# Performance work log

Measured on AMD Instinct MI355X. Metric: run time of the kernel, lower is better.

Reference implementation:

```python
import math
import jax
import jax.numpy as jnp
from jax import lax

D_MODEL = 1024
BATCH = 16
SEQ = 256
DEPTH = 4
DEC_BATCH = 8
DEC_SEQ = 2048
PAST_LEN = 512

GRID_W = 64
N_MIXERS = 3
N_LAYERS_A = (DEPTH + 2) // N_MIXERS
N_LAYERS_B = (DEPTH + 1) // N_MIXERS
N_LAYERS_C = DEPTH // N_MIXERS
D_FF = 4 * D_MODEL
N_MOD = 6
EPS = 1e-6
ROPE_THETA = 10000.0
Q_BLOCK = 128
H_A = 8
DK_A = 128
DV_A = 128
WK_A = H_A * DK_A
WV_A = H_A * DV_A
CONV_K = 3
CHUNK = 64
H_B = 8
Q_LORA = 384
KV_LORA = 256
NOPE_B = 128
ROPE_B = 64
V_B = 128
H_C = 8
KVH_C = 2
HD_C = 128


def rms_norm(x, g):
    xf = x.astype(jnp.float32)
    y = xf * lax.rsqrt(jnp.mean(xf * xf, axis=-1, keepdims=True) + EPS)
    return (y * g.astype(jnp.float32)).astype(x.dtype)


def l2_norm(x):
    xf = x.astype(jnp.float32)
    return (xf * lax.rsqrt(jnp.sum(xf * xf, axis=-1, keepdims=True) + EPS)).astype(x.dtype)


def adaln(cond, w_mod, b_mod):
    m = jax.nn.silu(cond) @ w_mod + b_mod
    return jnp.split(m[:, None, :], N_MOD, axis=-1)


def modulated_norm(x, g, shift, scale):
    return rms_norm(x, g) * (1 + scale) + shift


def sq_relu_mlp(h, w_in, w_out):
    return jnp.square(jax.nn.relu(h @ w_in)) @ w_out


def grid_positions(rows):
    row = jnp.repeat(jnp.arange(rows, dtype=jnp.float32), GRID_W)
    col = jnp.tile(jnp.arange(GRID_W, dtype=jnp.float32), rows)
    return row, col


def rope_1d(x, pos):
    half = x.shape[-1] // 2
    freqs = ROPE_THETA ** (-jnp.arange(half, dtype=jnp.float32) / half)
    ang = pos[:, None] * freqs[None, :]
    cos = jnp.cos(ang)[None, :, None, :]
    sin = jnp.sin(ang)[None, :, None, :]
    x1 = x[..., :half].astype(jnp.float32)
    x2 = x[..., half:].astype(jnp.float32)
    return jnp.concatenate([x1 * cos - x2 * sin, x1 * sin + x2 * cos], axis=-1).astype(x.dtype)


def axial_rope(x, row_pos, col_pos):
    half = x.shape[-1] // 2
    return jnp.concatenate([rope_1d(x[..., :half], row_pos), rope_1d(x[..., half:], col_pos)], axis=-1)


def block_attention(q, k, v):
    b, sq, h, dk = q.shape
    hk, dv = k.shape[2], v.shape[-1]
    grp = h // hk
    scale = dk ** -0.5
    qb = jnp.moveaxis(q.reshape(b, sq // Q_BLOCK, Q_BLOCK, hk, grp, dk), 1, 0)

    def one_block(q_blk):
        s = jnp.einsum('bqkgd,bskd->bkgqs', q_blk, k, preferred_element_type=jnp.float32) * scale
        p = jax.nn.softmax(s, axis=-1).astype(v.dtype)
        return jnp.einsum('bkgqs,bskd->bqkgd', p, v)

    o = lax.map(one_block, qb)
    return jnp.moveaxis(o, 0, 1).reshape(b, sq, h, dv)


def centred_depthwise_conv(x, w):
    pad = (CONV_K - 1) // 2
    return lax.conv_general_dilated(x, w[:, None, :].astype(x.dtype), window_strides=(1,),
                                    padding=[(pad, pad)], dimension_numbers=('NWC', 'WIO', 'NWC'),
                                    feature_group_count=x.shape[-1])


def gated_delta_chunked(q, k, v, g, beta, s0):
    f32 = jnp.float32
    b, n_tok, h, _ = q.shape
    dv = v.shape[-1]
    n = n_tok // CHUNK

    def chunks(t):
        t = t.astype(f32).reshape((b, n, CHUNK, h) + t.shape[3:])
        return jnp.moveaxis(t, 3, 1)

    qc, kc, vc, gc, bc = map(chunks, (q, k, v, g, beta))
    gcum = jnp.cumsum(gc, axis=-1)
    idx = jnp.arange(CHUNK)
    incl = idx[:, None] >= idx[None, :]
    strict = idx[:, None] > idx[None, :]
    decay = jnp.exp(jnp.where(incl, gcum[..., :, None] - gcum[..., None, :], -jnp.inf))
    kb = kc * bc[..., None]
    a_mat = jnp.where(strict, jnp.einsum('bhncd,bhnmd->bhncm', kb, kc) * decay, 0.0)
    lower = a_mat + jnp.eye(CHUNK, dtype=f32)
    rhs = jnp.concatenate([vc * bc[..., None], kb * jnp.exp(gcum)[..., None]], axis=-1)
    sol = lax.linalg.triangular_solve(lower, rhs, left_side=True, lower=True, unit_diagonal=True)
    u, w = sol[..., :dv], sol[..., dv:]
    qk = jnp.einsum('bhncd,bhnmd->bhncm', qc, kc) * decay
    q_dec = qc * jnp.exp(gcum)[..., None]
    k_dec = kc * jnp.exp(gcum[..., -1:] - gcum)[..., None]
    g_tot = jnp.exp(gcum[..., -1])
    xs = tuple(jnp.moveaxis(t, 2, 0) for t in (u, w, qk, q_dec, k_dec, g_tot))

    def step(state, xs_i):
        u_i, w_i, qk_i, qd_i, kd_i, gt_i = xs_i
        v_new = u_i - jnp.einsum('bhcd,bhde->bhce', w_i, state)
        o_i = jnp.einsum('bhcd,bhde->bhce', qd_i, state) + jnp.einsum('bhcm,bhme->bhce', qk_i, v_new)
        state = state * gt_i[..., None, None] + jnp.einsum('bhcd,bhce->bhde', kd_i, v_new)
        return state, o_i

    s_fin, o = lax.scan(step, s0.astype(f32), xs)
    o = jnp.transpose(o, (1, 0, 3, 2, 4)).reshape(b, n_tok, h, dv)
    return o.astype(v.dtype), s_fin


def gdn_mixer(h, p, s0_fwd, s0_bwd):
    w_in, conv_w, a_log, dt_bias, out_norm, w_out = p
    b, s, _ = h.shape
    proj = h @ w_in
    n_qkv = 2 * WK_A + WV_A
    qkv = jax.nn.silu(centred_depthwise_conv(proj[..., :n_qkv], conv_w))
    z = proj[..., n_qkv:n_qkv + WV_A]
    gb = proj[..., n_qkv + WV_A:].astype(jnp.float32).reshape(b, s, 2, 2, H_A)
    q = l2_norm(qkv[..., :WK_A].reshape(b, s, H_A, DK_A)) * (DK_A ** -0.5)
    k = l2_norm(qkv[..., WK_A:2 * WK_A].reshape(b, s, H_A, DK_A))
    v = qkv[..., 2 * WK_A:].reshape(b, s, H_A, DV_A)
    g = -jnp.exp(a_log.astype(jnp.float32)) * jax.nn.softplus(gb[:, :, 0] + dt_bias.astype(jnp.float32))
    beta = jax.nn.sigmoid(gb[:, :, 1])
    o_f, s_f = gated_delta_chunked(q, k, v, g[:, :, 0], beta[:, :, 0], s0_fwd)
    rev = lambda t: jnp.flip(t, axis=1)
    o_b, s_b = gated_delta_chunked(rev(q), rev(k), rev(v), rev(g[:, :, 1]), rev(beta[:, :, 1]), s0_bwd)
    o = rms_norm(o_f + rev(o_b), out_norm) * jax.nn.silu(z).reshape(b, s, H_A, DV_A)
    return o.reshape(b, s, WV_A) @ w_out, s_f, s_b


def mla_project(h, p):
    w_down, q_lat_g, kv_lat_g, w_uq, w_ukv, qn_nope, qn_rope, kn_nope, kn_rope, w_out = p
    b, s, _ = h.shape
    proj = h @ w_down
    cq = rms_norm(proj[..., :Q_LORA], q_lat_g)
    ckv = rms_norm(proj[..., Q_LORA:Q_LORA + KV_LORA], kv_lat_g)
    k_rope = rms_norm(proj[..., Q_LORA + KV_LORA:], kn_rope)
    q = (cq @ w_uq).reshape(b, s, H_B, NOPE_B + ROPE_B)
    return rms_norm(q[..., :NOPE_B], qn_nope), rms_norm(q[..., NOPE_B:], qn_rope), ckv, k_rope


def mla_keys_values(ckv, k_rope, p):
    w_ukv, kn_nope = p[4], p[7]
    b, s, _ = ckv.shape
    kv = (ckv @ w_ukv).reshape(b, s, H_B, NOPE_B + V_B)
    k_nope = rms_norm(kv[..., :NOPE_B], kn_nope)
    k_rope_h = jnp.broadcast_to(k_rope[:, :, None, :], (b, s, H_B, ROPE_B))
    return jnp.concatenate([k_nope, k_rope_h], axis=-1), kv[..., NOPE_B:]


def mla_context(h, p):
    b, s, _ = h.shape
    q_nope, q_rope, ckv, k_rope = mla_project(h, p)
    k, v = mla_keys_values(ckv, k_rope, p)
    o = block_attention(jnp.concatenate([q_nope, q_rope], axis=-1), k, v)
    return o.reshape(b, s, H_B * V_B) @ p[9], ckv, k_rope


def mla_latent(h, ckv_ctx, krope_ctx, row_pos, col_pos, p):
    b, s, _ = h.shape
    q_nope, q_rope, ckv, k_rope = mla_project(h, p)
    q_rope = axial_rope(q_rope, row_pos, col_pos)
    k_rope = axial_rope(k_rope[:, :, None, :], row_pos, col_pos)[:, :, 0]
    k_lat, v_lat = mla_keys_values(ckv, k_rope, p)
    k_ctx, v_ctx = mla_keys_values(ckv_ctx, krope_ctx, p)
    o = block_attention(jnp.concatenate([q_nope, q_rope], axis=-1),
                        jnp.concatenate([k_ctx, k_lat], axis=1), jnp.concatenate([v_ctx, v_lat], axis=1))
    return o.reshape(b, s, H_B * V_B) @ p[9]


def gqa_project(h, p):
    w_in, q_g, k_g, _ = p
    b, s, _ = h.shape
    proj = h @ w_in
    q = rms_norm(proj[..., :H_C * HD_C].reshape(b, s, H_C, HD_C), q_g)
    k = rms_norm(proj[..., H_C * HD_C:(H_C + KVH_C) * HD_C].reshape(b, s, KVH_C, HD_C), k_g)
    v = proj[..., (H_C + KVH_C) * HD_C:].reshape(b, s, KVH_C, HD_C)
    return q, k, v


def gqa_context(h, p):
    b, s, _ = h.shape
    q, k, v = gqa_project(h, p)
    o = block_attention(q, k, v)
    return o.reshape(b, s, H_C * HD_C) @ p[3], k, v


def gqa_latent(h, k_ctx, v_ctx, row_pos, col_pos, p):
    b, s, _ = h.shape
    q, k, v = gqa_project(h, p)
    q = axial_rope(q, row_pos, col_pos)
    k = axial_rope(k, row_pos, col_pos)
    o = block_attention(q, jnp.concatenate([k_ctx, k], axis=1), jnp.concatenate([v_ctx, v], axis=1))
    return o.reshape(b, s, H_C * HD_C) @ p[3]


def setup_inputs(seed: int = 0) -> dict:
    key = jax.random.key(seed)
    keys = iter(jax.random.split(key, 64))
    f32 = jnp.float32
    d = D_MODEL

    def normal(shape, scale):
        return scale * jax.random.normal(next(keys), shape, f32)

    def gain(shape):
        return 1.0 + 0.05 * jax.random.normal(next(keys), shape, f32)

    a_log = jnp.log(jax.random.uniform(next(keys), (N_LAYERS_A, 2, H_A), f32, 1.0, 16.0))
    dt = jnp.exp(jax.random.uniform(next(keys), (N_LAYERS_A, 2, H_A), f32, math.log(1e-3), math.log(1e-1)))
    dt_bias = dt + jnp.log(-jnp.expm1(-dt))
    return {
        'x_prompt': normal((BATCH, SEQ, d), 1.0),
        'x_sample': normal((DEC_BATCH, DEC_SEQ, d), 1.0),
        'state_gdn_fwd': normal((DEC_BATCH, N_LAYERS_A, H_A, DK_A, DV_A), 0.2),
        'state_gdn_bwd': normal((DEC_BATCH, N_LAYERS_A, H_A, DK_A, DV_A), 0.2),
        'cache_mla_ckv': normal((DEC_BATCH, N_LAYERS_B, PAST_LEN, KV_LORA), 1.0),
        'cache_mla_krope': normal((DEC_BATCH, N_LAYERS_B, PAST_LEN, ROPE_B), 1.0),
        'cache_gqa_k': normal((DEC_BATCH, N_LAYERS_C, PAST_LEN, KVH_C, HD_C), 1.0),
        'cache_gqa_v': normal((DEC_BATCH, N_LAYERS_C, PAST_LEN, KVH_C, HD_C), 1.0),
        'c': normal((DEC_BATCH, d), 1.0),
        'c_ctx': normal((d,), 1.0),
        'norm_mix': gain((DEPTH, d)),
        'norm_mlp': gain((DEPTH, d)),
# ... rest of the reference not shown
```

## Files before the change

### kernel.hip

```cpp
#include <hip/hip_runtime.h>
#include <hip/hip_cooperative_groups.h>
#include <cstdio>
namespace cg = cooperative_groups;

typedef unsigned short u16;
typedef __attribute__((ext_vector_type(8))) short bf16x8;
typedef __attribute__((ext_vector_type(4))) short bf16x4;
typedef __attribute__((ext_vector_type(4))) float f32x4;
typedef __attribute__((ext_vector_type(4))) unsigned u32x4;
typedef __attribute__((ext_vector_type(2))) unsigned u32x2;

#define DI __device__ __forceinline__

constexpr int NTOK = 20480;
constexpr int NPROMPT = 4096;
constexpr float EPS = 1e-6f;

constexpr size_t WS_MODS = 0;
constexpr size_t MODS_BYTES = 4ull * 9 * 6144 * 4;
constexpr size_t WS_BAR = 917504;
constexpr size_t WS_ROPE = 1048576;
constexpr size_t WS_WMIX = 1114112;
constexpr size_t WS_WMLP = 14090240;
constexpr size_t WS_HBUF = 30867456;
constexpr size_t WS_OBUF = 72810496;
constexpr size_t WS_R    = 114753536;
constexpr size_t R_ABUF = 0;
constexpr size_t R_PROJ = 0;
constexpr size_t R_VBUF = 167772160;
constexpr size_t R_TBUF = 209715200;
constexpr size_t R_GBUF = 251658240;
constexpr size_t R_GCB  = 254279680;
constexpr size_t R_BETA = 255590400;
constexpr size_t R_EG   = 256901120;
constexpr size_t R_ED   = 258211840;
constexpr size_t R_DPROJ = 0;
constexpr size_t R_Q    = 0;
constexpr size_t R_CQ   = 62914560;
constexpr size_t R_CKV  = 78643200;
constexpr size_t R_KM   = 91226112;
constexpr size_t R_VTM  = 166723584;
constexpr size_t R_KG   = 41943040;
constexpr size_t R_VTG  = 54525952;
constexpr size_t WM_IN = 0;
constexpr size_t WM_OUT = 4325376;
constexpr size_t WM_UQ = 5373952;
constexpr size_t WM_UKV = 5963776;
constexpr size_t O_SF = 20971520, O_SB = 25165824, O_CKV = 29360128, O_KR = 30408704, O_GK = 30670848, O_GV = 31719424;

struct P {
  const float* in[36];
  float* out;
  char* ws;
};

typedef __attribute__((ext_vector_type(2))) float f32x2_t;
typedef __attribute__((ext_vector_type(2))) __bf16 bf16x2_t;
DI u16 f2bf(float x) { return __builtin_bit_cast(u16, (__bf16)x); }
DI float bf2f(u16 h) { return __uint_as_float(((unsigned)h) << 16); }
DI unsigned pack2(float a, float b) { f32x2_t v; v[0] = a; v[1] = b; return __builtin_bit_cast(unsigned, __builtin_convertvector(v, bf16x2_t)); }
DI float bflo(unsigned w) { return __uint_as_float(w << 16); }
DI float bfhi(unsigned w) { return __uint_as_float(w & 0xffff0000u); }
DI f32x4 mma(bf16x8 a, bf16x8 b, f32x4 c) { return __builtin_amdgcn_mfma_f32_16x16x32_bf16(a, b, c, 0, 0, 0); }
DI bf16x8 pack8(f32x4 a, f32x4 b) {
  u32x4 p; p[0] = pack2(a[0], a[1]); p[1] = pack2(a[2], a[3]); p[2] = pack2(b[0], b[1]); p[3] = pack2(b[2], b[3]);
  return __builtin_bit_cast(bf16x8, p);
}
DI bf16x8 ld8(const u16* p) { return *(const bf16x8*)p; }
DI bf16x8 ld44(const u16* p0, const u16* p1) {
  u32x2 a = *(const u32x2*)p0; u32x2 b = *(const u32x2*)p1;
  u32x4 r; r[0] = a[0]; r[1] = a[1]; r[2] = b[0]; r[3] = b[1];
  return __builtin_bit_cast(bf16x8, r);
}
typedef __attribute__((ext_vector_type(4))) short s16x4_t;
DI bf16x8 ldtr(const u16* p, int row4_off) {
  typedef __attribute__((address_space(3))) s16x4_t lds4_t;
  const s16x4_t lo = __builtin_amdgcn_ds_read_tr16_b64_v4i16((lds4_t*)p);
  const s16x4_t hi = __builtin_amdgcn_ds_read_tr16_b64_v4i16((lds4_t*)(p + row4_off));
  return __builtin_shufflevector(lo, hi, 0, 1, 2, 3, 4, 5, 6, 7);
}
DI void st4bf(u16* p, float a, float b, float c, float d) { u32x2 v; v[0] = pack2(a, b); v[1] = pack2(c, d); *(u32x2*)p = v; }
DI float wave_sum(float v) {
  v += __shfl_xor(v, 1); v += __shfl_xor(v, 2); v += __shfl_xor(v, 4); v += __shfl_xor(v, 8); v += __shfl_xor(v, 16); v += __shfl_xor(v, 32);
  return v;
}
DI float sum_g(float v) { v += __shfl_xor(v, 16); v += __shfl_xor(v, 32); return v; }
DI int opaque_tid() { int t = threadIdx.x; asm volatile("" : "+v"(t)); return t; }
DI int opaque_bid() { int t = __builtin_amdgcn_readfirstlane((int)blockIdx.x); asm volatile("" : "+s"(t)); return t; }
DI char* opaque_ptr(char* q) {
  unsigned lo = __builtin_amdgcn_readfirstlane((unsigned)(size_t)q), hi = __builtin_amdgcn_readfirstlane((unsigned)((size_t)q >> 32));
  asm volatile("" : "+s"(lo), "+s"(hi));
  typedef __attribute__((address_space(1))) char gchar_t;
  return (char*)(gchar_t*)(((size_t)hi << 32) | (size_t)lo);
}
template <class T> DI T* as_global(T* q) { typedef __attribute__((address_space(1))) T gT; return (T*)(gT*)q; }
#define GIN(i) as_global(p.in[i])
#define GOUT as_global(p.out)
DI int cond_of(int t) { return t < NPROMPT ? 0 : 1 + ((t - NPROMPT) >> 11); }
DI int kvrow_of_tok(int t) { return t < NPROMPT ? t : NPROMPT + ((t - NPROMPT) >> 11) * 2560 + 512 + ((t - NPROMPT) & 2047); }

template <int NI, class Epi>
DI void gemm_tile(const u16* __restrict__ A, int lda, const u16* __restrict__ Bt, int ldb, int K, int m0, int n0, u16* smem, Epi& epi) {
  constexpr int MI = 16 / NI;
  constexpr int WN = 8 / NI;
  const int tid = opaque_tid(), lane = tid & 63, wid = tid >> 6, l15 = lane & 15, g = lane >> 4;
  const int wm = wid / WN, wn = wid % WN;
  u16* sA = smem; u16* sB = smem + 128 * 64;
  f32x4 acc[MI][NI];
#pragma unroll
// ... 266 lines not shown
        for (int hh = 0; hh < 2; ++hh) {
          const int h = (nt - 8) * 2 + hh;
          float ss = 0.f;
#pragma unroll
          for (int ni = 0; ni < 4; ++ni)
#pragma unroll
            for (int j = 0; j < 4; ++j) ss += acc[mi][hh * 4 + ni][j] * acc[mi][hh * 4 + ni][j];
          ss = sum_g(ss);
          const float rs = rsqrtf(ss * (1.f / 64.f) + EPS);
#pragma unroll
          for (int ni = 0; ni < 4; ++ni) {
            const float4 gv = *(const float4*)(grope + ni * 16 + g * 4);
            acc[mi][hh * 4 + ni][0] *= rs * gv.x; acc[mi][hh * 4 + ni][1] *= rs * gv.y; acc[mi][hh * 4 + ni][2] *= rs * gv.z; acc[mi][hh * 4 + ni][3] *= rs * gv.w;
          }
          if (!prompt) rope64(&acc[mi][hh * 4], rowp, colp, g, cosT, sinT);
#pragma unroll
          for (int ni = 0; ni < 4; ++ni)
            st4bf(Q + (size_t)m * 1536 + h * 192 + 128 + ni * 16 + g * 4, acc[mi][hh * 4 + ni][0], acc[mi][hh * 4 + ni][1], acc[mi][hh * 4 + ni][2], acc[mi][hh * 4 + ni][3]);
        }
      }
    }
  }
};
struct EpiMlaUkv {
  u16* Kb; u16* Vt; const float* gnope;
  template <int MI, int NI> DI void run(f32x4 (&acc)[MI][NI], int mr, int nc, int l15, int g) {
    const int nt = nc >> 7, h = nt >> 1;
#pragma unroll
    for (int mi = 0; mi < MI; ++mi) {
      const int m = mr + mi * 16 + l15;
      if ((nt & 1) == 0) {
        float ss = 0.f;
#pragma unroll
        for (int ni = 0; ni < NI; ++ni)
#pragma unroll
          for (int j = 0; j < 4; ++j) ss += acc[mi][ni][j] * acc[mi][ni][j];
        ss = sum_g(ss);
        const float rs = rsqrtf(ss * (1.f / 128.f) + EPS);
#pragma unroll
        for (int ni = 0; ni < NI; ++ni) {
          const float4 gv = *(const float4*)(gnope + ni * 16 + g * 4);
          st4bf(Kb + (size_t)m * 1536 + h * 192 + ni * 16 + g * 4, acc[mi][ni][0] * rs * gv.x, acc[mi][ni][1] * rs * gv.y, acc[mi][ni][2] * rs * gv.z, acc[mi][ni][3] * rs * gv.w);
        }
      } else {
        size_t base; int kvlen, pos;
        if (m < NPROMPT) { base = (size_t)(m >> 8) * 256 * 1024; kvlen = 256; pos = m & 255; }
        else { const int r = m - NPROMPT; const int b = r / 2560; base = (size_t)(NPROMPT + b * 2560) * 1024; kvlen = 2560; pos = r - b * 2560; }
#pragma unroll
        for (int ni = 0; ni < NI; ++ni)
#pragma unroll
          for (int j = 0; j < 4; ++j) Vt[base + (size_t)(h * 128 + ni * 16 + g * 4 + j) * kvlen + pos] = f2bf(acc[mi][ni][j]);
      }
    }
  }
};

DI void convert_tile(const float* __restrict__ W, int K, int N, u16* __restrict__ Bt, int tile, int perm, float* sT) {
  const int nkt = K >> 6;
  const int kt = tile % nkt, nt = tile / nkt;
  const int k0 = kt * 64, n0 = nt * 128;
  const int tid = opaque_tid();
  __syncthreads();
  {
    const int n = tid & 127, kq = tid >> 7;
    int nd = n0 + n, ns = nd;
    if (perm == 1) { if (nd < 1024) ns = (nd >> 7) * 192 + (nd & 127); else { const int x = nd - 1024; ns = (x >> 6) * 192 + 128 + (x & 63); } }
    const bool ok = nd < N;
    float wv[32];
#pragma unroll
    for (int r = 0; r < 32; ++r) wv[r] = ok ? W[(size_t)(k0 + r * 2 + kq) * N + ns] : 0.f;
#pragma unroll
    for (int r = 0; r < 32; ++r) sT[(r * 2 + kq) * 129 + n] = wv[r];
  }
  __syncthreads();
  {
    const int n = tid >> 1, kq = (tid & 1) * 32;
    u16* dst = Bt + (size_t)(n0 + n) * K + k0 + kq;
#pragma unroll
    for (int q = 0; q < 4; ++q) {
      u32x4 a;
#pragma unroll
      for (int e = 0; e < 4; ++e) a[e] = pack2(sT[(kq + q * 8 + 2 * e) * 129 + n], sT[(kq + q * 8 + 2 * e + 1) * 129 + n]);
      *(u32x4*)(dst + q * 8) = a;
    }
  }
}

DI void norm_rows(const P& p, int layer, bool from_input, int item, const float* gnorm, int shift_idx, int scale_idx) {
  const int tidn = opaque_tid();
  char* const ws = opaque_ptr(as_global(p.ws));
  const int lane = tidn & 63, wid = tidn >> 6;
  const int t = item * 8 + wid * 2;
  const float* x = from_input ? (t < NPROMPT ? GIN(0) + (size_t)t * 1024 : GIN(1) + (size_t)(t - NPROMPT) * 1024) : GOUT + (size_t)t * 1024;
  const float* mods = (const float*)(ws + WS_MODS) + ((size_t)layer * 9 + cond_of(t)) * 6144;
  u16* h = (u16*)(ws + WS_HBUF) + (size_t)t * 1024;
  float4 v[2][4]; float ss0 = 0.f, ss1 = 0.f;
#pragma unroll
  for (int e = 0; e < 4; ++e) { v[0][e] = *(const float4*)(x + e * 256 + lane * 4); v[1][e] = *(const float4*)(x + 1024 + e * 256 + lane * 4); }
#pragma unroll
  for (int e = 0; e < 4; ++e) {
    ss0 += v[0][e].x * v[0][e].x + v[0][e].y * v[0][e].y + v[0][e].z * v[0][e].z + v[0][e].w * v[0][e].w;
    ss1 += v[1][e].x * v[1][e].x + v[1][e].y * v[1][e].y + v[1][e].z * v[1][e].z + v[1][e].w * v[1][e].w;
  }
  ss0 = wave_sum(ss0); ss1 = wave_sum(ss1);
  const float rs0 = rsqrtf(ss0 * (1.f / 1024.f) + EPS), rs1 = rsqrtf(ss1 * (1.f / 1024.f) + EPS);
#pragma unroll
  for (int e = 0; e < 4; ++e) {
    const int c = e * 256 + lane * 4;
    const float4 gv = *(const float4*)(gnorm + c);
    const float4 sc = *(const float4*)(mods + scale_idx * 1024 + c);
    const float4 sh = *(const float4*)(mods + shift_idx * 1024 + c);
    const float m0 = gv.x * (1.f + sc.x), m1 = gv.y * (1.f + sc.y), m2 = gv.z * (1.f + sc.z), m3 = gv.w * (1.f + sc.w);
    st4bf(h + c, v[0][e].x * rs0 * m0 + sh.x, v[0][e].y * rs0 * m1 + sh.y, v[0][e].z * rs0 * m2 + sh.z, v[0][e].w * rs0 * m3 + sh.w);
    st4bf(h + 1024 + c, v[1][e].x * rs1 * m0 + sh.x, v[1][e].y * rs1 * m1 + sh.y, v[1][e].z * rs1 * m2 + sh.z, v[1][e].w * rs1 * m3 + sh.w);
  }
}

template <int DK, int HK>
DI void attn_phase(const u16* __restrict__ Q, const u16* __restrict__ Kb, const u16* __restrict__ Vt, u16* __restrict__ obuf, char* smem_raw) {
  const int bid = opaque_bid();
  constexpr int KS = DK / 32, KSTR = DK, QSTR = 8 * DK, KROW = HK * DK, GRP = 8 / HK;
  constexpr int CPR = DK / 8;
  constexpr int KCH = 64 * CPR / 256;
  u16* sK = (u16*)smem_raw;
  u16* sV = sK + 64 * KSTR;
  const int tid = opaque_tid(), lane = tid & 63, wid = tid >> 6, l15 = lane & 15, g = lane >> 4;
  const float sc = rsqrtf((float)DK) * 1.4426950408889634f;
  for (int item = bid; item < 1280; item += gridDim.x) {
    int qb, h, kvlen, tokbase, kvbase;
    if (item < 1024) { const int b = item >> 7, rem = item & 127; h = rem & 7; qb = rem >> 3; kvlen = 2560; tokbase = NPROMPT + b * 2048; kvbase = NPROMPT + b * 2560; }
    else { const int it2 = item - 1024; const int b = it2 >> 4, rem = it2 & 15; h = rem & 7; qb = rem >> 3; kvlen = 256; tokbase = b * 256; kvbase = b * 256; }
    const int kvh = h / GRP;
    const u16* Kp = Kb + (size_t)kvbase * KROW + kvh * DK;
    const u16* Vp = Vt + (size_t)kvbase * (HK * 128) + (size_t)kvh * 128 * kvlen;
    const int qrow0 = tokbase + qb * 128 + wid * 32;
    bf16x8 qf[2][KS];
#pragma unroll
    for (int qi = 0; qi < 2; ++qi)
#pragma unroll
      for (int ks = 0; ks < KS; ++ks) qf[qi][ks] = ld8(Q + (size_t)(qrow0 + qi * 16 + l15) * QSTR + h * DK + ks * 32 + g * 8);
    f32x4 ot[2][8];
#pragma unroll
    for (int qi = 0; qi < 2; ++qi)
#pragma unroll
      for (int dj = 0; dj < 8; ++dj) { ot[qi][dj][0] = 0.f; ot[qi][dj][1] = 0.f; ot[qi][dj][2] = 0.f; ot[qi][dj][3] = 0.f; }
    float mrun[2] = {-1e30f, -1e30f}, lrun[2] = {0.f, 0.f};
    const int ntiles = kvlen >> 6;
    const unsigned toffK = (unsigned)((tid >> 3) * KROW + (tid & 7) * 8), toffV = (unsigned)((tid >> 3) * kvlen + (tid & 7) * 8);
    const int kx = tid >> 3;
    const int kperm = ((kx >> 2) & 1) * 16 + (kx >> 3) * 4 + (kx & 3);
    const int kswz = (CPR == 16) ? (kperm & 15) : ((kperm >> 1) & 7);
    const int ldsoffK = kperm * KSTR;
    const int ldsoffV = (tid >> 3) * 64 + (((tid & 7) ^ (((tid >> 3) >> 1) & 7)) * 8);
    u32x4 rk[KCH], rv[4];
#pragma unroll
    for (int i = 0; i < KCH; ++i) { const int rh = i & 1, cgp = i >> 1; rk[i] = *(const u32x4*)(Kp + (size_t)(rh * 32 * KROW + cgp * 64) + toffK); }
#pragma unroll
    for (int i = 0; i < 4; ++i) rv[i] = *(const u32x4*)(Vp + (size_t)i * 32 * kvlen + toffV);
    for (int kt = 0; kt < ntiles; ++kt) {
      const u16* Kt = Kp + (size_t)(kt + 1) * 64 * KROW;
      const u16* Vtp = Vp + (kt + 1) * 64;
      const bool more = kt + 1 < ntiles;
      __syncthreads();
#pragma unroll
      for (int i = 0; i < KCH; ++i) { const int rh = i & 1, cgp = i >> 1; const int c = (tid & 7) + 8 * cgp; const int pos = (CPR == 16) ? (c ^ kswz) : ((c & ~7) | ((c & 7) ^ kswz)); *(u32x4*)(sK + ldsoffK + rh * 32 * KSTR + pos * 8) = rk[i]; }
#pragma unroll
// ... 520 lines not shown
  __shared__ __attribute__((aligned(16))) char smem[60416];
  const int tid = opaque_tid(), lane = tid & 63, wid = tid >> 6;
  const int G = gridDim.x;
  __shared__ uint4 xb_words;
  if (threadIdx.x == 0) xb_words = make_uint4(0u, 0u, 0u, 0u);
  __syncthreads();
  (void)xcd_barrier_post((unsigned*)(as_global(p.ws) + WS_BAR), (volatile LAS unsigned*)&xb_words);
#define GSYNC() do { XcdBarrier xb_; xb_.bar = (unsigned*)(opaque_ptr(as_global(p.ws)) + WS_BAR); xb_.x = xb_xcc_id(); xb_.st = (volatile LAS unsigned*)&xb_words; xcd_barrier(xb_); } while (0)
  const int bid0 = opaque_bid();
  {
  char* const ws0 = opaque_ptr(as_global(p.ws));
  float* mods = (float*)(ws0 + WS_MODS);
  float* ropeT = (float*)(ws0 + WS_ROPE);
  float* cosG = ropeT, *sinG = ropeT + 2048, *cosM = ropeT + 4096, *sinM = ropeT + 5120;

  {
    float* sc = (float*)smem;
    float* red = sc + 9 * 128;
    float* part = (float*)(ws0 + WS_R);
    for (int item = bid0; item < 3072; item += G) {
      const int ks = item & 7, cgp = (item >> 3) % 96, layer = item / 768;
      __syncthreads();
      for (int e = tid; e < 9 * 128; e += 256) {
        const int ci = e >> 7, k = ks * 128 + (e & 127);
        const float v = ci == 0 ? GIN(9)[k] : GIN(8)[(ci - 1) * 1024 + k];
        sc[e] = v / (1.f + expf(-v));
      }
      __syncthreads();
      const int col = tid & 63, kg = tid >> 6;
      const float* wp = GIN(12) + ((size_t)layer * 1024 + ks * 128 + kg * 32) * 6144 + cgp * 64 + col;
      float acc[9];
#pragma unroll
      for (int ci = 0; ci < 9; ++ci) acc[ci] = 0.f;
      float wvv[32];
#pragma unroll
      for (int kk = 0; kk < 32; ++kk) wvv[kk] = wp[(size_t)kk * 6144];
#pragma unroll
      for (int kk = 0; kk < 32; ++kk) {
#pragma unroll
        for (int ci = 0; ci < 9; ++ci) acc[ci] += sc[ci * 128 + kg * 32 + kk] * wvv[kk];
      }
#pragma unroll
      for (int ci = 0; ci < 9; ++ci) red[(kg * 64 + col) * 9 + ci] = acc[ci];
      __syncthreads();
      if (kg == 0) {
        const int n = cgp * 64 + col;
        const float bias = ks == 0 ? GIN(13)[(size_t)layer * 6144 + n] : 0.f;
#pragma unroll
        for (int ci = 0; ci < 9; ++ci) {
          const float s = red[col * 9 + ci] + red[(64 + col) * 9 + ci] + red[(128 + col) * 9 + ci] + red[(192 + col) * 9 + ci] + bias;
          part[(size_t)ks * 221184 + ((size_t)layer * 9 + ci) * 6144 + n] = s;
        }
      }
    }
    if (bid0 == G - 1) {
      for (int e = tid; e < 2048; e += 256) { const int pos = e >> 5, f = e & 31; const float fr = powf(10000.f, -(float)f / 32.f); const float a = (float)pos * fr; cosG[e] = cosf(a); sinG[e] = sinf(a); }
      for (int e = tid; e < 1024; e += 256) { const int pos = e >> 4, f = e & 15; const float fr = powf(10000.f, -(float)f / 16.f); const float a = (float)pos * fr; cosM[e] = cosf(a); sinM[e] = sinf(a); }
    }
  }
  if (gridDim.x == 0x7fffffffu) grid.sync();
  GSYNC();
  {
    const float* part = (const float*)(ws0 + WS_R);
    for (int e = bid0 * 256 + tid; e < 221184; e += G * 256) {
      float sacc = 0.f;
#pragma unroll
      for (int ks = 0; ks < 8; ++ks) sacc += part[(size_t)ks * 221184 + e];
      mods[e] = sacc;
    }
  }
  }
  GSYNC();

#pragma unroll 1
  for (int layer = 0; layer < 4; ++layer) {
    const int kind = layer % 3, j = layer / 3;
    const int bid = opaque_bid();
    char* const ws = opaque_ptr(as_global(p.ws));
    float* mods = (float*)(ws + WS_MODS);
    float* ropeT = (float*)(ws + WS_ROPE);
    float* cosG = ropeT, *sinG = ropeT + 2048, *cosM = ropeT + 4096, *sinM = ropeT + 5120;
    u16* hbuf = (u16*)(ws + WS_HBUF);
    u16* obuf = (u16*)(ws + WS_OBUF);
    u16* wmix = (u16*)(ws + WS_WMIX);
    u16* wmlp = (u16*)(ws + WS_WMLP);
    char* R = ws + WS_R;
    const float* lmods = mods + (size_t)layer * 9 * 6144;
    {
      for (int it = bid; it < 2560; it += G) norm_rows(p, layer, layer == 0, it, GIN(10) + layer * 1024, 0, 1);
      float* sT = (float*)smem;
      for (int it = bid; it < 1024; it += G) {
        if (it < 512) convert_tile(GIN(14) + (size_t)layer * 1024 * 4096, 1024, 4096, wmlp, it, 0, sT);
        else convert_tile(GIN(15) + (size_t)layer * 4096 * 1024, 4096, 1024, wmlp + 4194304, it - 512, 0, sT);
      }
      if (kind == 0) {
        for (int it = bid; it < 528 + 128; it += G) {
          if (it < 528) convert_tile(GIN(16) + (size_t)j * 1024 * 4128, 1024, 4128, wmix + WM_IN, it, 0, sT);
          else convert_tile(GIN(21) + (size_t)j * 1024 * 1024, 1024, 1024, wmix + WM_OUT, it - 528, 0, sT);
        }
      } else if (kind == 1) {
        for (int it = bid; it < 96 + 72 + 64 + 128; it += G) {
          if (it < 96) convert_tile(GIN(22), 1024, 704, wmix + WM_IN, it, 0, sT);
          else if (it < 168) convert_tile(GIN(25), 384, 1536, wmix + WM_UQ, it - 96, 1, sT);
          else if (it < 232) convert_tile(GIN(26), 256, 2048, wmix + WM_UKV, it - 168, 0, sT);
          else convert_tile(GIN(31), 1024, 1024, wmix + WM_OUT, it - 232, 0, sT);
        }
      } else {
        for (int it = bid; it < 192 + 128; it += G) {
          if (it < 192) convert_tile(GIN(32), 1024, 1536, wmix + WM_IN, it, 0, sT);
          else convert_tile(GIN(35), 1024, 1024, wmix + WM_OUT, it - 192, 0, sT);
        }
        u16* Kg = (u16*)(R + R_KG); u16* Vg = (u16*)(R + R_VTG);
        const int tid = opaque_tid();
        for (int it = bid; it < 512; it += G) {
          const int b = it >> 6, s0 = (it & 63) * 8;
          const int ch = tid;
          float kv[8], vv[8];
#pragma unroll
          for (int e = 0; e < 8; ++e) { kv[e] = GIN(6)[((size_t)b * 512 + s0 + e) * 256 + ch]; vv[e] = GIN(7)[((size_t)b * 512 + s0 + e) * 256 + ch]; }
#pragma unroll
          for (int e = 0; e < 8; ++e) Kg[(size_t)(NPROMPT + b * 2560 + s0 + e) * 256 + ch] = f2bf(kv[e]);
          u32x4 o; o[0] = pack2(vv[0], vv[1]); o[1] = pack2(vv[2], vv[3]); o[2] = pack2(vv[4], vv[5]); o[3] = pack2(vv[6], vv[7]);
          *(u32x4*)(Vg + (size_t)(NPROMPT + b * 2560) * 256 + (size_t)ch * 2560 + s0) = o;
        }
      }
    }
    GSYNC();

    if (kind == 0) {
      {
        EpiGdnIn epi; epi.proj = (u16*)(R + R_PROJ); epi.gbuf = (float*)(R + R_GBUF);
        for (int it = bid; it < 160 * 16; it += G) { const int mt = it >> 4, nt = it & 15; gemm_tile_wide(hbuf, 1024, wmix + WM_IN, 1024, 1024, mt * 128, nt * 256, (u16*)smem, epi); }
        for (int it = bid; it < 160; it += G) gemm_tile<4>(hbuf, 1024, wmix + WM_IN, 1024, 1024, it * 128, 4096, (u16*)smem, epi);
      }
      GSYNC();
      gdn_chunk_phase(p, j, smem);
      GSYNC();
      gdn_scan_phase(p, j, smem);
      GSYNC();
      {
        const u16* pr = (const u16*)(R + R_PROJ);
        const float* on = GIN(20) + j * 128;
        const int tid = opaque_tid();
        for (int t4 = bid; t4 < NTOK / 4; t4 += G) {
          const int h = tid >> 5, c = (tid & 31) * 4;
          u32x2 fv[4], bv[4], zv[4];
#pragma unroll
          for (int u = 0; u < 4; ++u) {
            const u16* row = pr + (size_t)(t4 * 4 + u) * 4096;
            fv[u] = *(const u32x2*)(row + h * 128 + c); bv[u] = *(const u32x2*)(row + 1024 + h * 128 + c); zv[u] = *(const u32x2*)(row + 3072 + h * 128 + c);
          }
          const float4 gn = *(const float4*)(on + c);
          const float gg[4] = {gn.x, gn.y, gn.z, gn.w};
#pragma unroll
          for (int u = 0; u < 4; ++u) {
            const u32x2 f = fv[u], b = bv[u], z = zv[u];
            float o[4] = {bflo(f[0]) + bflo(b[0]), bfhi(f[0]) + bfhi(b[0]), bflo(f[1]) + bflo(b[1]), bfhi(f[1]) + bfhi(b[1])};
            float zz[4] = {bflo(z[0]), bfhi(z[0]), bflo(z[1]), bfhi(z[1])};
            float ss = o[0] * o[0] + o[1] * o[1] + o[2] * o[2] + o[3] * o[3];
            ss += __shfl_xor(ss, 1); ss += __shfl_xor(ss, 2); ss += __shfl_xor(ss, 4); ss += __shfl_xor(ss, 8); ss += __shfl_xor(ss, 16);
            const float rs = rsqrtf(ss * (1.f / 128.f) + EPS);
            float y[4];
#pragma unroll
            for (int e = 0; e < 4; ++e) y[e] = o[e] * rs * gg[e] * (zz[e] / (1.f + __expf(-zz[e])));
            st4bf(obuf + (size_t)(t4 * 4 + u) * 1024 + h * 128 + c, y[0], y[1], y[2], y[3]);
          }
        }
      }
      GSYNC();
    } else if (kind == 1) {
      {
        EpiF32 epi; epi.dst = (float*)(R + R_DPROJ); epi.ld = 768;
        for (int it = bid; it < 160 * 6; it += G) { const int mt = it / 6, nt = it % 6; gemm_tile<4>(hbuf, 1024, wmix + WM_IN, 1024, 1024, mt * 128, nt * 128, (u16*)smem, epi); }
      }
      GSYNC();
      {
        const float* dproj = (const float*)(R + R_DPROJ);
        u16* cq = (u16*)(R + R_CQ); u16* ckv = (u16*)(R + R_CKV); u16* Km = (u16*)(R + R_KM);
        const int tid = opaque_tid(), lane = tid & 63, wid = tid >> 6;
        for (int it = bid; it < 6144; it += G) {
          const int row = it * 4 + wid;
          if (row < NTOK) {
            const int t = row;
            const float* pr = dproj + (size_t)t * 768;
            float v[6]; float ss = 0.f;
#pragma unroll
            for (int e = 0; e < 6; ++e) { v[e] = pr[lane + 64 * e]; ss += v[e] * v[e]; }
            ss = wave_sum(ss);
            float rs = rsqrtf(ss * (1.f / 384.f) + EPS);
#pragma unroll
            for (int e = 0; e < 6; ++e) cq[(size_t)t * 384 + lane + 64 * e] = f2bf(v[e] * rs * GIN(23)[lane + 64 * e]);
            const int kvrow = kvrow_of_tok(t);
            float wv[4]; ss = 0.f;
#pragma unroll
            for (int e = 0; e < 4; ++e) { wv[e] = pr[384 + lane + 64 * e]; ss += wv[e] * wv[e]; }
            ss = wave_sum(ss);
            rs = rsqrtf(ss * (1.f / 256.f) + EPS);
#pragma unroll
            for (int e = 0; e < 4; ++e) {
              const float o = wv[e] * rs * GIN(24)[lane + 64 * e];
              ckv[(size_t)kvrow * 256 + lane + 64 * e] = f2bf(o);
              if (t < NPROMPT) GOUT[O_CKV + (size_t)t * 256 + lane + 64 * e] = o;
            }
            const float x = pr[640 + lane];
            ss = wave_sum(x * x);
            float kr = x * rsqrtf(ss * (1.f / 64.f) + EPS) * GIN(30)[lane];
            if (t < NPROMPT) GOUT[O_KR + (size_t)t * 64 + lane] = kr;
            else {
              const int s = (t - NPROMPT) & 2047;
              const int pos = lane < 32 ? (s >> 6) : (s & 63);
              const float cs = cosM[pos * 16 + (lane & 15)], sn = sinM[pos * 16 + (lane & 15)];
              const float partner = __shfl_xor(kr, 16);
              kr = ((lane & 16) == 0) ? kr * cs - partner * sn : partner * sn + kr * cs;
            }
            const u16 kb = f2bf(kr);
#pragma unroll
            for (int hh = 0; hh < 8; ++hh) Km[(size_t)kvrow * 1536 + hh * 192 + 128 + lane] = kb;
          } else {
            const int r = row - NTOK; const int b = r >> 9, s = r & 511;
            const int kvrow = NPROMPT + b * 2560 + s;
#pragma unroll
            for (int e = 0; e < 4; ++e) ckv[(size_t)kvrow * 256 + lane + 64 * e] = f2bf(GIN(4)[((size_t)b * 512 + s) * 256 + lane + 64 * e]);
            const u16 kb = f2bf(GIN(5)[((size_t)b * 512 + s) * 64 + lane]);
#pragma unroll
            for (int hh = 0; hh < 8; ++hh) Km[(size_t)kvrow * 1536 + hh * 192 + 128 + lane] = kb;
          }
        }
      }
      GSYNC();
      {
        EpiMlaUq e1; e1.Q = (u16*)(R + R_Q); e1.gnope = GIN(27); e1.grope = GIN(28); e1.cosT = cosM; e1.sinT = sinM;
        for (int it = bid; it < 160 * 12; it += G) { const int mt = it / 12, nt = it % 12; gemm_tile<8>((const u16*)(R + R_CQ), 384, wmix + WM_UQ, 384, 384, mt * 128, nt * 128, (u16*)smem, e1); }
        EpiMlaUkv e2; e2.Kb = (u16*)(R + R_KM); e2.Vt = (u16*)(R + R_VTM); e2.gnope = GIN(29);
        for (int it = bid; it < 192 * 16; it += G) { const int mt = it / 16, nt = it % 16; gemm_tile<8>((const u16*)(R + R_CKV), 256, wmix + WM_UKV, 256, 256, mt * 128, nt * 128, (u16*)smem, e2); }
      }
      GSYNC();
      attn_phase<192, 8>((const u16*)(R + R_Q), (const u16*)(R + R_KM), (const u16*)(R + R_VTM), obuf, smem);
      GSYNC();
    } else {
      {
        EpiGqaIn epi; epi.Q = (u16*)(R + R_Q); epi.Kb = (u16*)(R + R_KG); epi.Vt = (u16*)(R + R_VTG); epi.qg = GIN(33); epi.kg = GIN(34); epi.cosT = cosG; epi.sinT = sinG; epi.out = GOUT;
        for (int it = bid; it < 160 * 12; it += G) { const int mt = it / 12, nt = it % 12; gemm_tile<8>(hbuf, 1024, wmix + WM_IN, 1024, 1024, mt * 128, nt * 128, (u16*)smem, epi); }
      }
      GSYNC();
      attn_phase<128, 2>((const u16*)(R + R_Q), (const u16*)(R + R_KG), (const u16*)(R + R_VTG), obuf, smem);
      GSYNC();
    }

    for (int it = bid; it < 768; it += G) {
      const bool wide = it < 512;
      int m0, n0;
      if (wide) { m0 = (it >> 2) * 128; n0 = (it & 3) * 256; } else { const int ix = it - 512; m0 = (128 + (ix >> 3)) * 128; n0 = (ix & 7) * 128; }
      EpiResid epi;
      epi.xin = (layer == 0) ? (m0 < NPROMPT ? GIN(0) : GIN(1) - (size_t)NPROMPT * 1024) : GOUT;
      epi.xout = GOUT; epi.gate = lmods + (size_t)cond_of(m0) * 6144 + 2 * 1024;
      if (wide) gemm_tile_wide(obuf, 1024, wmix + WM_OUT, 1024, 1024, m0, n0, (u16*)smem, epi);
      else gemm_tile<4>(obuf, 1024, wmix + WM_OUT, 1024, 1024, m0, n0, (u16*)smem, epi);
    }
    GSYNC();
    for (int it = bid; it < 2560; it += G) norm_rows(p, layer, false, it, GIN(11) + layer * 1024, 3, 4);
    GSYNC();
    {
      EpiMlpIn epi; epi.abuf = (u16*)(R + R_ABUF);
      for (int it = bid; it < 160 * 16; it += G) { const int mt = it >> 4, nt = it & 15; gemm_tile_wide(hbuf, 1024, wmlp, 1024, 1024, mt * 128, nt * 256, (u16*)smem, epi); }
    }
    GSYNC();
    for (int it = bid; it < 768; it += G) {
      const bool wide = it < 512;
      int m0, n0;
      if (wide) { m0 = (it >> 2) * 128; n0 = (it & 3) * 256; } else { const int ix = it - 512; m0 = (128 + (ix >> 3)) * 128; n0 = (ix & 7) * 128; }
      EpiResid epi; epi.xin = GOUT; epi.xout = GOUT; epi.gate = lmods + (size_t)cond_of(m0) * 6144 + 5 * 1024;
      if (wide) gemm_tile_wide((const u16*)(R + R_ABUF), 4096, wmlp + 4194304, 4096, 4096, m0, n0, (u16*)smem, epi);
      else gemm_tile<4>((const u16*)(R + R_ABUF), 4096, wmlp + 4194304, 4096, 4096, m0, n0, (u16*)smem, epi);
    }
    GSYNC();
  }
}

extern "C" void kernel_launch(void* const* d_in, const int* in_sizes, int n_in, void* d_out, int out_size, void* d_ws, size_t ws_size, hipStream_t stream) {
  static int grid_blocks = 0;
  if (!grid_blocks) {
    int dev = 0, cus = 0, per_cu = 0;
    hipGetDevice(&dev);
    hipDeviceGetAttribute(&cus, hipDeviceAttributeMultiprocessorCount, dev);
    hipOccupancyMaxActiveBlocksPerMultiprocessor(&per_cu, fwd_megakernel, 256, 0);
    if (per_cu < 1) per_cu = 1;
    if (per_cu > 2) per_cu = 2;
    grid_blocks = cus * per_cu;
  }
  P p{};
  for (int i = 0; i < 36; ++i) p.in[i] = (const float*)d_in[i];
  p.out = (float*)d_out;
  p.ws = (char*)d_ws;
  (void)hipMemsetAsync((char*)d_ws + WS_BAR, 0, XCD_BAR_WORDS * 4, stream);
  void* args[] = {&p};
  hipError_t e = hipLaunchCooperativeKernel((void*)fwd_megakernel, dim3(grid_blocks), dim3(256), args, 0, stream);
  if (e != hipSuccess) fprintf(stderr, "cooperative launch failed: %s (grid %d)\n", hipGetErrorString(e), grid_blocks);
}
```

Baseline: 4.915 ms.

## Double-buffer bf16 weights and prefetch next layer's conversion on idle blocks

Weights for the mixer and MLP now live in two ping-pong workspace regions. While the MLP-out GEMM runs (768 tiles), blocks with index at least 256 convert the next layer's fp32 weights into the alternate buffer, so the conversion no longer sits serially at the start of each layer. When the grid has 256 blocks or fewer it falls back to converting at layer start. The change uses extra workspace and adds contention on the idle blocks, and it relies on the workspace being large enough for the new offsets.

New measurement: 4.864 ms. About the same (-1.0%).

```diff
diff --git a/kernel.hip b/kernel.hip
--- a/kernel.hip
+++ b/kernel.hip
@@ -25,6 +25,8 @@
 constexpr size_t WS_HBUF = 30867456;
 constexpr size_t WS_OBUF = 72810496;
 constexpr size_t WS_R    = 114753536;
+constexpr size_t WS_W2MIX = 374276096;
+constexpr size_t WS_W2MLP = 387252224;
 constexpr size_t R_ABUF = 0;
 constexpr size_t R_PROJ = 0;
 constexpr size_t R_VBUF = 167772160;
@@ -457,6 +459,32 @@
 #pragma unroll
       for (int e = 0; e < 4; ++e) a[e] = pack2(sT[(kq + q * 8 + 2 * e) * 129 + n], sT[(kq + q * 8 + 2 * e + 1) * 129 + n]);
       *(u32x4*)(dst + q * 8) = a;
+    }
+  }
+}
+
+DI void convert_layer(const P& p, int L, u16* wmixL, u16* wmlpL, int start, int stride, float* sT) {
+  const int kindL = L % 3, jL = L / 3;
+  for (int it = start; it < 1024; it += stride) {
+    if (it < 512) convert_tile(GIN(14) + (size_t)L * 1024 * 4096, 1024, 4096, wmlpL, it, 0, sT);
+    else convert_tile(GIN(15) + (size_t)L * 4096 * 1024, 4096, 1024, wmlpL + 4194304, it - 512, 0, sT);
+  }
+  if (kindL == 0) {
+    for (int it = start; it < 528 + 128; it += stride) {
+      if (it < 528) convert_tile(GIN(16) + (size_t)jL * 1024 * 4128, 1024, 4128, wmixL + WM_IN, it, 0, sT);
+      else convert_tile(GIN(21) + (size_t)jL * 1024 * 1024, 1024, 1024, wmixL + WM_OUT, it - 528, 0, sT);
+    }
+  } else if (kindL == 1) {
+    for (int it = start; it < 96 + 72 + 64 + 128; it += stride) {
+      if (it < 96) convert_tile(GIN(22), 1024, 704, wmixL + WM_IN, it, 0, sT);
+      else if (it < 168) convert_tile(GIN(25), 384, 1536, wmixL + WM_UQ, it - 96, 1, sT);
+      else if (it < 232) convert_tile(GIN(26), 256, 2048, wmixL + WM_UKV, it - 168, 0, sT);
+      else convert_tile(GIN(31), 1024, 1024, wmixL + WM_OUT, it - 232, 0, sT);
+    }
+  } else {
+    for (int it = start; it < 192 + 128; it += stride) {
+      if (it < 192) convert_tile(GIN(32), 1024, 1536, wmixL + WM_IN, it, 0, sT);
+      else convert_tile(GIN(35), 1024, 1024, wmixL + WM_OUT, it - 192, 0, sT);
     }
   }
 }
@@ -1143,34 +1171,16 @@
     float* cosG = ropeT, *sinG = ropeT + 2048, *cosM = ropeT + 4096, *sinM = ropeT + 5120;
     u16* hbuf = (u16*)(ws + WS_HBUF);
     u16* obuf = (u16*)(ws + WS_OBUF);
-    u16* wmix = (u16*)(ws + WS_WMIX);
-    u16* wmlp = (u16*)(ws + WS_WMLP);
+    u16* wmix = (u16*)(ws + ((layer & 1) ? WS_W2MIX : WS_WMIX));
+    u16* wmlp = (u16*)(ws + ((layer & 1) ? WS_W2MLP : WS_WMLP));
+    u16* wmixN = (u16*)(ws + ((layer & 1) ? WS_WMIX : WS_W2MIX));
+    u16* wmlpN = (u16*)(ws + ((layer & 1) ? WS_WMLP : WS_W2MLP));
     char* R = ws + WS_R;
     const float* lmods = mods + (size_t)layer * 9 * 6144;
     {
       for (int it = bid; it < 2560; it += G) norm_rows(p, layer, layer == 0, it, GIN(10) + layer * 1024, 0, 1);
-      float* sT = (float*)smem;
-      for (int it = bid; it < 1024; it += G) {
-        if (it < 512) convert_tile(GIN(14) + (size_t)layer * 1024 * 4096, 1024, 4096, wmlp, it, 0, sT);
-        else convert_tile(GIN(15) + (size_t)layer * 4096 * 1024, 4096, 1024, wmlp + 4194304, it - 512, 0, sT);
-      }
-      if (kind == 0) {
-        for (int it = bid; it < 528 + 128; it += G) {
-          if (it < 528) convert_tile(GIN(16) + (size_t)j * 1024 * 4128, 1024, 4128, wmix + WM_IN, it, 0, sT);
-          else convert_tile(GIN(21) + (size_t)j * 1024 * 1024, 1024, 1024, wmix + WM_OUT, it - 528, 0, sT);
-        }
-      } else if (kind == 1) {
-        for (int it = bid; it < 96 + 72 + 64 + 128; it += G) {
-          if (it < 96) convert_tile(GIN(22), 1024, 704, wmix + WM_IN, it, 0, sT);
-          else if (it < 168) convert_tile(GIN(25), 384, 1536, wmix + WM_UQ, it - 96, 1, sT);
-          else if (it < 232) convert_tile(GIN(26), 256, 2048, wmix + WM_UKV, it - 168, 0, sT);
-          else convert_tile(GIN(31), 1024, 1024, wmix + WM_OUT, it - 232, 0, sT);
-        }
-      } else {
-        for (int it = bid; it < 192 + 128; it += G) {
-          if (it < 192) convert_tile(GIN(32), 1024, 1536, wmix + WM_IN, it, 0, sT);
-          else convert_tile(GIN(35), 1024, 1024, wmix + WM_OUT, it - 192, 0, sT);
-        }
+      if (layer == 0 || G <= 256) convert_layer(p, layer, wmix, wmlp, bid, G, (float*)smem);
+      if (kind == 2) {
         u16* Kg = (u16*)(R + R_KG); u16* Vg = (u16*)(R + R_VTG);
         const int tid = opaque_tid();
         for (int it = bid; it < 512; it += G) {
@@ -1334,6 +1344,7 @@
       if (wide) gemm_tile_wide((const u16*)(R + R_ABUF), 4096, wmlp + 4194304, 4096, 4096, m0, n0, (u16*)smem, epi);
       else gemm_tile<4>((const u16*)(R + R_ABUF), 4096, wmlp + 4194304, 4096, 4096, m0, n0, (u16*)smem, epi);
     }
+    if (G > 256 && layer < 3 && bid >= 256) convert_layer(p, layer + 1, wmixN, wmlpN, bid - 256, G - 256, (float*)smem);
     GSYNC();
   }
 }
```
